# Kernel tuning notes

Measured on AMD Instinct MI355X. Metric: run time of the kernel, lower is better.

The kernel has to match this reference:

```python
import math
import jax, jax.numpy as jnp
from jax import lax
import numpy as np

D_MODEL = 1024
BATCH = 8
SEQ = 4096
DEPTH = 2
DEC_BATCH = 8
DEC_SEQ = 64

CHUNK = 64
N_META = 16
EPS = 1e-6
F32 = jnp.float32

SSD_HEADS = 8
SSD_HEAD_DIM = 64
SSD_INNER = SSD_HEADS * SSD_HEAD_DIM
SSD_GROUPS = 2
SSD_STATE = 128
SSD_CONV = 4
SSD_CONV_DIM = SSD_INNER + 2 * SSD_GROUPS * SSD_STATE
SSD_IN = SSD_INNER + SSD_CONV_DIM + SSD_HEADS

RW_HEADS = 8
RW_HEAD_DIM = 64
RW_DIM = RW_HEADS * RW_HEAD_DIM
RW_DECAY_LORA = 64
RW_A_LORA = 64
RW_GATE_LORA = 128
RW_IN = 3 * RW_DIM + RW_DECAY_LORA + RW_A_LORA + RW_GATE_LORA
RW_GN_EPS = 64e-5

HG_HEADS = 4
HG_KEY = 128
HG_VAL = 128
HG_KDIM = HG_HEADS * HG_KEY
HG_VDIM = HG_HEADS * HG_VAL
HG_IN = 2 * HG_KDIM + 2 * HG_VDIM

D_MIX = SSD_INNER + RW_DIM + HG_VDIM
N_IN = SSD_IN + RW_IN + HG_IN
D_FF = -(-8 * D_MODEL // (3 * 256)) * 256
EXP_CLAMP = 60.0


def _split(a, sizes):
    return jnp.split(a, np.cumsum(sizes)[:-1].tolist(), axis=-1)


def _rmsnorm(x, w):
    xf = x.astype(F32)
    y = xf * lax.rsqrt(jnp.mean(jnp.square(xf), -1, keepdims=True) + EPS)
    return (y * w.astype(F32)).astype(x.dtype)


def _group_rmsnorm(x, w, n_groups):
    shp = x.shape
    xf = x.astype(F32).reshape(shp[:-1] + (n_groups, shp[-1] // n_groups))
    y = xf * lax.rsqrt(jnp.mean(jnp.square(xf), -1, keepdims=True) + EPS)
    return y.reshape(shp) * w.astype(F32)


def _group_layernorm(x, w, b, n_groups, eps):
    shp = x.shape
    xf = x.astype(F32).reshape(shp[:-1] + (n_groups, shp[-1] // n_groups))
    mu = jnp.mean(xf, -1, keepdims=True)
    var = jnp.mean(jnp.square(xf - mu), -1, keepdims=True)
    y = (xf - mu) * lax.rsqrt(var + eps)
    return y.reshape(shp) * w.astype(F32) + b.astype(F32)


def _masked_exp(diff, mask):
    return jnp.where(mask, jnp.exp(jnp.where(mask, diff, 0.0)), 0.0)


def _causal_conv(u, buf, w, b):
    up = jnp.concatenate([buf.astype(u.dtype), u], axis=1)
    T = u.shape[1]
    y = sum(up[:, j:j + T] * w[j] for j in range(SSD_CONV)) + b
    return jax.nn.silu(y), up[:, -(SSD_CONV - 1):]


def _token_shift(u, prev, mu):
    shifted = jnp.concatenate([prev[:, None].astype(u.dtype), u[:, :-1]], axis=1)
    return u + (shifted - u) * mu, u[:, -1]


def _ssd_chunk_scan(x, loga, Bm, Cm, h0, chunk):
    b, T = x.shape[:2]
    n = T // chunk
    R = SSD_HEADS // SSD_GROUPS
    mask = jnp.tril(jnp.ones((chunk, chunk), bool))[None, :, :, None, None]

    def blocks(a):
        return jnp.moveaxis(a.astype(F32).reshape((b, n, chunk) + a.shape[2:]), 1, 0)

    def step(h, inp):
        xc, ac, bc, cc = inp
        xg = xc.reshape(b, chunk, SSD_GROUPS, R, SSD_HEAD_DIM)
        cum = jnp.cumsum(ac, axis=1).reshape(b, chunk, SSD_GROUPS, R)
        L = _masked_exp(cum[:, :, None] - cum[:, None], mask)
        cb = jnp.einsum('bign,bjgn->bijg', cc, bc)
        y = jnp.einsum('bijgr,bjgrp->bigrp', L * cb[..., None], xg)
        y = y + jnp.einsum('bign,bgrpn->bigrp', cc, h) * jnp.exp(cum)[..., None]
        h = h * jnp.exp(cum[:, -1])[..., None, None] + jnp.einsum(
            'bjgrp,bjgn->bgrpn', xg * jnp.exp(cum[:, -1:] - cum)[..., None], bc)
        return h, y

    hg0 = h0.astype(F32).reshape(b, SSD_GROUPS, R, SSD_HEAD_DIM, SSD_STATE)
    hT, ys = lax.scan(step, hg0, (blocks(x), blocks(loga), blocks(Bm), blocks(Cm)))
    y = jnp.moveaxis(ys, 0, 1).reshape(b, T, SSD_HEADS, SSD_HEAD_DIM)
    return y, hT.reshape(b, SSD_HEADS, SSD_HEAD_DIM, SSD_STATE)


def _gla_chunk_scan(q, k, v, logf, S0, chunk):
    b, T, H, K = q.shape
    n = T // chunk
    mask = jnp.tril(jnp.ones((chunk, chunk), bool))[None, :, :, None, None]

    def blocks(a):
        return jnp.moveaxis(a.astype(F32).reshape((b, n, chunk) + a.shape[2:]), 1, 0)

    def step(S, inp):
        qc, kc, vc, fc = inp
        cum = jnp.cumsum(fc, axis=1)
        dec = _masked_exp(cum[:, :, None] - cum[:, None], mask)
        A = jnp.einsum('bijhk,bjhk->bijh', dec * qc[:, :, None], kc)
        o = jnp.einsum('bijh,bjhv->bihv', A, vc) + jnp.einsum('bihk,bhkv->bihv', qc * jnp.exp(cum), S)
        S = S * jnp.exp(cum[:, -1])[..., None] + jnp.einsum(
            'bjhk,bjhv->bhkv', kc * jnp.exp(cum[:, -1:] - cum), vc)
        return S, o

    ST, os_ = lax.scan(step, S0.astype(F32), tuple(blocks(a) for a in (q, k, v, logf)))
    return jnp.moveaxis(os_, 0, 1).reshape(b, T, H, v.shape[-1]), ST


def _rwkv7_scan(r, w, k, v, a, bb, S0):
    def step(S, inp):
        rt, wt, kt, vt, at, bt = inp
        sa = jnp.einsum('bhvk,bhk->bhv', S, at)
        S = S * wt[:, :, None, :] + sa[..., None] * bt[:, :, None, :] + vt[..., None] * kt[:, :, None, :]
        return S, jnp.einsum('bhvk,bhk->bhv', S, rt)

    xs = tuple(jnp.moveaxis(t.astype(F32), 1, 0) for t in (r, w, k, v, a, bb))
    ST, outs = lax.scan(step, S0.astype(F32), xs)
    return jnp.moveaxis(outs, 0, 1), ST


def _run_segments(scan_fn, arrays, state, segs):
    outs, start = [], 0
    for length, chunk in segs:
        y, state = scan_fn(*[a[:, start:start + length] for a in arrays], state, chunk)
        outs.append(y)
        start += length
    return jnp.concatenate(outs, axis=1), state


def _lower_bounds(logits):
    s = jax.nn.softmax(logits.astype(F32), axis=0)
    return jnp.cumsum(s, axis=0) - s[0]


def _mixer(h, l, ssm0, conv0, rw0, shift0, hg0, segs, p):
    b, T, _ = h.shape
    proj = jnp.einsum('btd,dn->btn', h, p['w_in'][l])
    z, xbc, dt_raw, rw_in, hg_in = _split(proj, [SSD_INNER, SSD_CONV_DIM, SSD_HEADS, RW_IN, HG_IN])

    xbc, conv_new = _causal_conv(xbc, conv0, p['conv_w'][l], p['conv_b'][l])
    xs, Bm, Cm = _split(xbc.astype(F32), [SSD_INNER, SSD_GROUPS * SSD_STATE, SSD_GROUPS * SSD_STATE])
    dt = jax.nn.softplus(dt_raw.astype(F32) + p['dt_bias'][l])
    loga = -jnp.exp(p['a_log'][l].astype(F32)) * dt
    xh = xs.reshape(b, T, SSD_HEADS, SSD_HEAD_DIM)
    y_ssd, ssm_new = _run_segments(
        _ssd_chunk_scan,
        (xh * dt[..., None], loga, Bm.reshape(b, T, SSD_GROUPS, SSD_STATE), Cm.reshape(b, T, SSD_GROUPS, SSD_STATE)),
        ssm0, segs)
    y_ssd = (y_ssd + p['d_skip'][l][:, None] * xh).reshape(b, T, SSD_INNER)
    y_ssd = _group_rmsnorm(y_ssd * jax.nn.silu(z.astype(F32)), p['ssd_norm_w'][l], SSD_GROUPS)

    rw_in, shift_new = _token_shift(rw_in, shift0, p['rw_mu'][l])
    r, k, v, xw, xa, xg = _split(rw_in.astype(F32), [RW_DIM] * 3 + [RW_DECAY_LORA, RW_A_LORA, RW_GATE_LORA])
    logw = -jax.nn.softplus(-(p['rw_w0'][l] + jnp.tanh(xw) @ p['rw_w2'][l])) - 0.5
    decay = jnp.exp(-jnp.exp(logw))
    a = jax.nn.sigmoid(p['rw_a0'][l] + xa @ p['rw_a2'][l])
    g = jax.nn.sigmoid(xg) @ p['rw_g2'][l]
    heads = lambda t: t.reshape(b, T, RW_HEADS, RW_HEAD_DIM)
    kk = heads(k * p['rw_kk'][l])
    kk = kk * lax.rsqrt(jnp.sum(kk * kk, -1, keepdims=True) + 1e-12)
    k = k * (1.0 + (a - 1.0) * p['rw_ka'][l])
    rh, kh, vh, ah = heads(r), heads(k), heads(v), heads(a)
    o_rw, rw_new = _rwkv7_scan(rh, heads(decay), kh, vh, -kk, kk * ah, rw0)
    o_rw = _group_layernorm(o_rw.reshape(b, T, RW_DIM), p['rw_lnx_w'][l], p['rw_lnx_b'][l], RW_HEADS, RW_GN_EPS)
    bonus = jnp.sum(rh * kh * p['rw_rk'][l].reshape(RW_HEADS, RW_HEAD_DIM), -1, keepdims=True) * vh
    y_rw = (o_rw + bonus.reshape(b, T, RW_DIM)) * g

    q, fz, inp, gg = _split(hg_in.astype(F32), [HG_KDIM, HG_KDIM, HG_VDIM, HG_VDIM])
    lb = _lower_bounds(p['hg_lb_logits'])[l]
    logf = jax.nn.log_sigmoid(fz) + jnp.log1p(lb * jnp.exp(jnp.minimum(-fz, EXP_CLAMP)))
    kg = (1.0 - lb) * jax.nn.sigmoid(-fz)
    hk = lambda t: t.reshape(b, T, HG_HEADS, HG_KEY)
    o_hg, hg_new = _run_segments(
        _gla_chunk_scan, (hk(q), hk(kg), inp.reshape(b, T, HG_HEADS, HG_VAL), hk(logf)), hg0, segs)
    y_hg = _group_rmsnorm(o_hg.reshape(b, T, HG_VDIM), p['hg_norm_w'][l], HG_HEADS) * jax.nn.silu(gg)

    y = jnp.concatenate([y_ssd, y_rw, y_hg], axis=-1).astype(h.dtype)
    out = jnp.einsum('btm,md->btd', y, p['w_out'][l])
    dt_ = h.dtype
    return out, (ssm_new.astype(dt_), conv_new.astype(dt_), rw_new.astype(dt_),
                 shift_new.astype(dt_), hg_new.astype(dt_))


def _swiglu(h, wg, wu, wd):
    return (jax.nn.silu(h @ wg) * (h @ wu)) @ wd


def _trunk(x, states, segs, p):
    new = [[] for _ in range(5)]
    for l in range(DEPTH):
        st = [s[l] for s in states]
        m, ns = _mixer(_rmsnorm(x, p['norm1_w'][l]), l, *st, segs, p)
        x = x + m
        x = x + _swiglu(_rmsnorm(x, p['norm2_w'][l]), p['w_gate'][l], p['w_up'][l], p['w_down'][l])
        for lst, s in zip(new, ns):
            lst.append(s)
    return _rmsnorm(x, p['final_norm_w']), [jnp.stack(lst) for lst in new]


def setup_inputs(seed: int = 0) -> dict:
    k = jax.random.split(jax.random.key(seed), 40)

    def nrm(i, shape, scale):
        return jax.random.normal(k[i], shape, jnp.float32) * scale

    L = DEPTH
    dt0 = jnp.exp(jax.random.uniform(k[12], (L, SSD_HEADS), jnp.float32, math.log(1e-3), math.log(1e-1)))
    return {
        'x_prompt': nrm(0, (BATCH, SEQ, D_MODEL), 1.0),
        'x_sample': nrm(1, (DEC_BATCH, DEC_SEQ, D_MODEL), 1.0),
        'state_ssm': nrm(2, (L, DEC_BATCH, SSD_HEADS, SSD_HEAD_DIM, SSD_STATE), 0.1),
        'state_conv': nrm(3, (L, DEC_BATCH, SSD_CONV - 1, SSD_CONV_DIM), 1.0),
        'state_rwkv': nrm(4, (L, DEC_BATCH, RW_HEADS, RW_HEAD_DIM, RW_HEAD_DIM), 0.1),
        'state_shift': nrm(5, (L, DEC_BATCH, RW_IN), 1.0),
# ... rest of the reference not shown
```

## Files before the change

kernel.hip:

```cpp
#include <hip/hip_runtime.h>
#include <hip/hip_bf16.h>
#include <hip/hip_cooperative_groups.h>
#include <cstdio>
namespace cg = cooperative_groups;

#ifndef MEGA
#define MEGA 1
#endif

typedef unsigned short u16;
using bf16x8 = __attribute__((ext_vector_type(8))) short;
using f32x16 = __attribute__((ext_vector_type(16))) float;
using f32x4v = __attribute__((ext_vector_type(4))) float;

constexpr int DM = 1024;
constexpr int M_TOT = 33408;
constexpr int M_PROMPT = 32896;
constexpr int T_P = 4112;
constexpr int LDP = 5376;
constexpr int N_IN = 5384;
constexpr int D_FF = 2816;
constexpr int NBLK16 = M_TOT / 16;
constexpr int C_Z = 0, C_R = 512, C_GG = 1024, C_XBC = 1536, C_K = 2560, C_V = 3072, C_XW = 3584, C_XA = 3648,
              C_XG = 3712, C_Q = 3840, C_F = 4352, C_I = 4864;
constexpr long O_YP = 0, O_YS = 33554432, O_PSSM = 34078720, O_PCONV = 35127296, O_PRWKV = 35176448,
               O_PSHIFT = 35700736, O_PHGRN = 35729408, O_SSSM = 36777984, O_SCONV = 37826560,
               O_SRWKV = 37875712, O_SSHIFT = 38400000, O_SHGRN = 38428672;

constexpr long OFF_W1T = 0, OFF_WOT = 5505024, OFF_WGU = 7077888, OFF_WDT = 12845056, OFF_W2T = 15728640, OFF_A2T = 15761408, OFF_G2T = 15794176, WB_TOTAL = 15859712;
constexpr long FOFF_RS = 0, FOFF_DTRAW = 33408, FOFF_RKS = 300672, FB_TOTAL = 567936;
struct Params {
  const float *x_prompt, *x_sample, *state_ssm, *state_conv, *state_rwkv, *state_shift, *state_hgrn, *meta,
      *norm1_w, *w_in, *conv_w, *conv_b, *dt_bias, *a_log, *d_skip, *ssd_norm_w, *rw_mu, *rw_w0, *rw_w2, *rw_a0,
      *rw_a2, *rw_g2, *rw_kk, *rw_ka, *rw_rk, *rw_lnx_w, *rw_lnx_b, *hg_lb, *hg_norm_w, *w_out, *norm2_w, *w_gate,
      *w_up, *w_down, *final_w;
  float* out;
  u16 *XB, *PROJ, *WB, *BND, *BND2, *ORW, *RWX;
  float *FB;
  unsigned* bar;
};

__device__ __forceinline__ u16 f2bf(float f) {
  unsigned u = __float_as_uint(f);
  u += 0x7fffu + ((u >> 16) & 1u);
  return (u16)(u >> 16);
}
__device__ __forceinline__ float bf2f(u16 h) { return __uint_as_float(((unsigned)h) << 16); }
__device__ __forceinline__ float frcp_(float x) { return __builtin_amdgcn_rcpf(x); }
__device__ __forceinline__ float sigmoidf_(float x) { return frcp_(1.f + __expf(-x)); }
__device__ __forceinline__ float siluf_(float x) { return x * frcp_(1.f + __expf(-x)); }
__device__ __forceinline__ float softplusf_(float x) { return x > 20.f ? x : log1pf(__expf(x)); }

template <int CTRL>
__device__ __forceinline__ float dppf(float v) {
  return __int_as_float(__builtin_amdgcn_update_dpp(0, __float_as_int(v), CTRL, 0xF, 0xF, true));
}
__device__ __forceinline__ float sum16(float v) {
  v += dppf<0xB1>(v);
  v += dppf<0x4E>(v);
  v += dppf<0x141>(v);
  v += dppf<0x140>(v);
  return v;
}
__device__ __forceinline__ void sum16x2(float& a, float& b) {
  a += dppf<0xB1>(a); b += dppf<0xB1>(b);
  a += dppf<0x4E>(a); b += dppf<0x4E>(b);
  a += dppf<0x141>(a); b += dppf<0x141>(b);
  a += dppf<0x140>(a); b += dppf<0x140>(b);
}

__device__ __forceinline__ float sum8(float v) {
  v += dppf<0xB1>(v);
  v += dppf<0x4E>(v);
  v += dppf<0x141>(v);
  return v;
}
__device__ __forceinline__ void unpack8(const uint4& r, float* f) {
  f[0] = __uint_as_float(r.x << 16); f[1] = __uint_as_float(r.x & 0xffff0000u);
  f[2] = __uint_as_float(r.y << 16); f[3] = __uint_as_float(r.y & 0xffff0000u);
  f[4] = __uint_as_float(r.z << 16); f[5] = __uint_as_float(r.z & 0xffff0000u);
  f[6] = __uint_as_float(r.w << 16); f[7] = __uint_as_float(r.w & 0xffff0000u);
}
__device__ __forceinline__ uint4 pack8(const float* f) {
  uint4 r;
  r.x = f2bf(f[0]) | ((unsigned)f2bf(f[1]) << 16);
  r.y = f2bf(f[2]) | ((unsigned)f2bf(f[3]) << 16);
  r.z = f2bf(f[4]) | ((unsigned)f2bf(f[5]) << 16);
  r.w = f2bf(f[6]) | ((unsigned)f2bf(f[7]) << 16);
  return r;
}
__device__ __forceinline__ void ld8(const float* p, float* f) {
  float4 a = *(const float4*)p, b = *(const float4*)(p + 4);
  f[0] = a.x; f[1] = a.y; f[2] = a.z; f[3] = a.w; f[4] = b.x; f[5] = b.y; f[6] = b.z; f[7] = b.w;
}
__device__ __forceinline__ float sum64(float v) {
  v = sum16(v);
  v += __shfl_xor(v, 16);
  v += __shfl_xor(v, 32);
  return v;
}

#define NOPK(x) asm("" : "+v"(x))
__device__ __forceinline__ int opaque_tid() {
  int t = threadIdx.x;
  asm volatile("" : "+v"(t));
  return t;
}
__device__ __forceinline__ int opaque_s(int v) {
  asm volatile("" : "+s"(v));
  return v;
}
#define BID opaque_s((int)blockIdx.x)
#define NBLK opaque_s((int)gridDim.x)
__device__ __forceinline__ int seq_base(int s) { return s < 8 ? s * T_P : M_PROMPT + (s - 8) * 64; }
__device__ __forceinline__ int seq_len(int s) { return s < 8 ? T_P : 64; }

__device__ __forceinline__ void phase_embed(const Params& p) {
  const long n4 = (long)M_TOT * 256;
  for (long idx = (long)BID * 256 + threadIdx.x, st_ = (long)NBLK * 256; idx < n4; idx += st_) {
    int m = (int)(idx >> 8), c4 = ((int)idx & 255) * 4;
    const float* src;
    if (m < M_PROMPT) {
      int b = m / T_P, t = m - b * T_P;
      src = (t < 16) ? p.meta + (long)t * DM : p.x_prompt + ((long)b * 4096 + (t - 16)) * DM;
    } else {
      src = p.x_sample + (long)(m - M_PROMPT) * DM;
    }
    float4 v = *(const float4*)(src + c4);
    ushort4 o;
    o.x = f2bf(v.x); o.y = f2bf(v.y); o.z = f2bf(v.z); o.w = f2bf(v.w);
    *(ushort4*)(p.XB + (long)m * DM + c4) = o;
  }
}

template <bool HAS_SCALE>
__device__ __forceinline__ void conv_tile(const float* __restrict__ src, int ldsrc, int srccol0, const float* __restrict__ scale,
                          u16* __restrict__ dst, int K, int k0, int n0, float* tile  ) {
  const int tid = opaque_tid();
  __syncthreads();
  {
    int nn = tid & 63, kb = tid >> 6;
#pragma unroll
    for (int i = 0; i < 16; ++i) {
      int kk = kb + 4 * i;
      float v = src[(long)(k0 + kk) * ldsrc + srccol0 + nn];
      if (HAS_SCALE) v *= scale[k0 + kk];
      tile[kk * 65 + nn] = v;
    }
  }
  __syncthreads();
  {
    int nn = tid >> 2, kq = (tid & 3) * 16;
    u16* d = dst + (long)(n0 + nn) * K + k0 + kq;
#pragma unroll
    for (int j = 0; j < 16; j += 2) {
      unsigned w = f2bf(tile[(kq + j) * 65 + nn]) | ((unsigned)f2bf(tile[(kq + j + 1) * 65 + nn]) << 16);
      *(unsigned*)(d + j) = w;
    }
  }
}

__device__ __forceinline__ int w1_srccol(int n0) {
  if (n0 < 512) return n0;
  if (n0 < 1024) return n0 - 512 + 1544;
  if (n0 < 1536) return n0 - 1024 + 4872;
  if (n0 < 2560) return n0 - 1536 + 512;
  if (n0 < 3840) return n0 - 2560 + 2056;
  return n0 - 3840 + 3336;
}

constexpr int CV_W1 = 16 * 84, CV_WO = 24 * 16, CV_WGU = 16 * 88, CV_WD = 44 * 16;
constexpr int CV_LORA = 32;
constexpr int CV_TOTAL = CV_W1 + CV_WO + CV_WGU + CV_WD + CV_LORA;

__device__ __forceinline__ void phase_convert(const Params& p, int l, float* smem) {
  for (int u = BID, nb_ = NBLK; u < CV_TOTAL; u += nb_) {
    if (u < CV_W1) {
// ... 174 lines not shown
  }
    G_LOAD(x, 0);
    G_LOAD(y, 1);
    G_LOAD(z, 2);
    __builtin_amdgcn_sched_barrier(0);
    __syncthreads();
    G_STORE(x, 0);
    __syncthreads();
#define G_STEP(T, SNEXT, SFREE, BUF)                          \
    if ((T) < nk) {                                           \
      if ((T) + 1 < nk) G_STORE(SNEXT, (BUF) ^ 1);            \
      if ((T) + 3 < nk) G_LOAD(SFREE, (T) + 3);               \
      __builtin_amdgcn_sched_barrier(0);                      \
      G_COMPUTE(BUF);                                         \
      __builtin_amdgcn_sched_barrier(0);                      \
      __syncthreads();                                        \
    }
    for (int kt = 0; kt < nk; kt += 6) {
      G_STEP(kt + 0, y, x, 0);
      G_STEP(kt + 1, z, y, 1);
      G_STEP(kt + 2, x, z, 0);
      G_STEP(kt + 3, y, x, 1);
      G_STEP(kt + 4, z, y, 0);
      G_STEP(kt + 5, x, z, 1);
    }
#undef G_STEP
#undef G_LOAD
#undef G_STORE
#undef G_COMPUTE
    const int colb = pn * 128 + wn * 64 + (lane & 31);
    const int rowb = pm * 128 + wm * 64 + 4 * (lane >> 5);
    if (MODE == 1) {
#pragma unroll
      for (int i = 0; i < 2; ++i)
#pragma unroll
        for (int r = 0; r < 16; ++r) {
          int row = rowb + i * 32 + (r & 3) + 8 * (r >> 2);
          float rs = (p.FB + FOFF_RS)[row];
#pragma unroll
          for (int j = 0; j < 2; ++j) {
            int col = colb + j * 32;
            u16 v = f2bf(acc[i][j][r] * rs);
            p.PROJ[(long)row * LDP + col] = v;
            if ((row & 15) == 15) {
              int jj = -1;
              if (col >= C_R && col < C_GG) jj = col - C_R;
              else if (col >= C_K && col < C_Q) jj = col - C_K + 512;
              if (jj >= 0) p.BND[(long)(row >> 4) * 1792 + jj] = v;
            }
            if ((row & 15) >= 13 && col >= C_XBC + 512 && col < C_XBC + 1024)
              p.BND2[((long)(row >> 4) * 3 + ((row & 15) - 13)) * 512 + (col - (C_XBC + 512))] = v;
          }
        }
    } else if (MODE == 2) {
#pragma unroll
      for (int i = 0; i < 2; ++i)
#pragma unroll
        for (int r = 0; r < 16; ++r) {
          int row = rowb + i * 32 + (r & 3) + 8 * (r >> 2);
#pragma unroll
          for (int j = 0; j < 2; ++j) {
            int col = colb + j * 32;
            u16* px = p.XB + (long)row * DM + col;
            *px = f2bf(bf2f(*px) + acc[i][j][r]);
          }
        }
    } else {
      const int cact = pn * 64 + wn * 32 + (lane & 31);
      u16* ACT = p.PROJ;
#pragma unroll
      for (int i = 0; i < 2; ++i)
#pragma unroll
        for (int r = 0; r < 16; ++r) {
          int row = rowb + i * 32 + (r & 3) + 8 * (r >> 2);
          float rs = (p.FB + FOFF_RS)[row];
          float g = acc[i][0][r] * rs, u = acc[i][1][r] * rs;
          ACT[(long)row * D_FF + cact] = f2bf(siluf_(g) * u);
        }
    }
  }
}

__device__ __forceinline__ void phase_pre(const Params& p, int l, float* smem) {
  const int tid = opaque_tid(), lane = tid & 63, wid = tid >> 6;
  u16* XWb = (u16*)smem;
  u16* XAb = (u16*)smem + 16 * 72;
  constexpr int LDW = 260;
  float* AW = smem + 1152;
  float* AA = smem + 1152 + 16 * LDW;
  const float* mu = p.rw_mu + l * 1792;
  for (int blk = BID, nb_ = NBLK; blk < NBLK16; blk += nb_) {
    const int m0 = blk * 16;
    int s, t0;
    if (m0 < M_PROMPT) { s = m0 / T_P; t0 = m0 - s * T_P; } else { s = 8 + (m0 - M_PROMPT) / 64; t0 = (m0 - M_PROMPT) & 63; }
    const bool first = (t0 == 0);
    auto prev_of = [&](int j) -> float {
      if (!first) return bf2f(p.BND[(long)(blk - 1) * 1792 + j]);
      if (s < 8) return 0.f;
      return p.state_shift[((long)l * 8 + (s - 8)) * 1792 + j];
    };
    __syncthreads();
    {
      int j = 1536 + tid;
      float mj = mu[j];
      float pv = prev_of(j);
      u16* col = p.PROJ + (long)m0 * LDP + C_XW + tid;
#pragma unroll
      for (int t = 0; t < 16; ++t) {
        float x = bf2f(col[(long)t * LDP]);
        float sh = x + (pv - x) * mj;
        pv = x;
        if (tid < 64) XWb[t * 72 + tid] = f2bf(tanhf(sh));
        else if (tid < 128) XAb[t * 72 + (tid - 64)] = f2bf(sh);
        else col[(long)t * LDP] = f2bf(sigmoidf_(sh));
      }
    }
    __syncthreads();
#pragma unroll 1
    for (int c = 0; c < 2; ++c) {
      const int ch = tid + 256 * c;
      const int head = wid + 4 * c;
      float aw[16], aa[16];
      {
        bf16x8 axw[2], axa[2];
#pragma unroll
        for (int ks = 0; ks < 2; ++ks) {
          axw[ks] = *(const bf16x8*)(XWb + (lane & 15) * 72 + ks * 32 + (lane >> 4) * 8);
          axa[ks] = *(const bf16x8*)(XAb + (lane & 15) * 72 + ks * 32 + (lane >> 4) * 8);
        }
#pragma unroll
        for (int nt = 0; nt < 4; ++nt) {
          const int ncol = (wid * 4 + nt) * 16 + (lane & 15);
          const int n = c * 256 + ncol;
          f32x4v accw = {0.f, 0.f, 0.f, 0.f}, acca = {0.f, 0.f, 0.f, 0.f};
#pragma unroll
          for (int ks = 0; ks < 2; ++ks) {
            bf16x8 bw = *(const bf16x8*)((p.WB + OFF_W2T) + n * 64 + ks * 32 + (lane >> 4) * 8);
            bf16x8 ba = *(const bf16x8*)((p.WB + OFF_A2T) + n * 64 + ks * 32 + (lane >> 4) * 8);
            accw = __builtin_amdgcn_mfma_f32_16x16x32_bf16(axw[ks], bw, accw, 0, 0, 0);
            acca = __builtin_amdgcn_mfma_f32_16x16x32_bf16(axa[ks], ba, acca, 0, 0, 0);
          }
#pragma unroll
          for (int r = 0; r < 4; ++r) {
            AW[((lane >> 4) * 4 + r) * LDW + ncol] = accw[r];
            AA[((lane >> 4) * 4 + r) * LDW + ncol] = acca[r];
          }
        }
        __syncthreads();
#pragma unroll
        for (int t = 0; t < 16; ++t) { aw[t] = AW[t * LDW + tid]; aa[t] = AA[t * LDW + tid]; }
        __syncthreads();
      }
      {
        float w0 = p.rw_w0[l * 512 + ch], a0 = p.rw_a0[l * 512 + ch];
#pragma unroll
        for (int t = 0; t < 16; ++t) {
          float lw = -softplusf_(-(w0 + aw[t])) - 0.5f;
          float u = -__expf(lw);
          p.RWX[(long)(m0 + t) * 1536 + ch] = f2bf(u);
          aa[t] = sigmoidf_(a0 + aa[t]);
        }
      }
      float rt[16];
      {
        float mj = mu[ch];
        float pv = prev_of(ch);
        u16* col = p.PROJ + (long)m0 * LDP + C_R + ch;
#pragma unroll
        for (int t = 0; t < 16; ++t) {
          float x = bf2f(col[(long)t * LDP]);
          rt[t] = x + (pv - x) * mj;
          pv = x;
        }
#pragma unroll
        for (int t = 0; t < 16; ++t) col[(long)t * LDP] = f2bf(rt[t]);
      }
      {
        float mj = mu[512 + ch];
        float pv = prev_of(512 + ch);
        float kkw = p.rw_kk[l * 512 + ch], kaw = p.rw_ka[l * 512 + ch], rkw = p.rw_rk[l * 512 + ch];
        u16* col = p.PROJ + (long)m0 * LDP + C_K + ch;
        float kt[16];
#pragma unroll
        for (int t = 0; t < 16; ++t) {
          float x = bf2f(col[(long)t * LDP]);
          kt[t] = x + (pv - x) * mj;
          pv = x;
        }
#pragma unroll
        for (int t = 0; t < 16; ++t) {
          float kkv = kt[t] * kkw;
          float ssq = sum64(kkv * kkv);
          float kk = kkv * rsqrtf(ssq + 1e-12f);
          float a = aa[t];
          float kp = kt[t] * (1.f + (a - 1.f) * kaw);
          float rks = sum64(rt[t] * kp * rkw);
          col[(long)t * LDP] = f2bf(kp);
          p.RWX[(long)(m0 + t) * 1536 + 512 + ch] = f2bf(kk);
          p.RWX[(long)(m0 + t) * 1536 + 1024 + ch] = f2bf(kk * a);
          if (lane == 0) (p.FB + FOFF_RKS)[(long)(m0 + t) * 8 + head] = rks;
        }
      }
      {
        float mj = mu[1024 + ch];
        float pv = prev_of(1024 + ch);
        u16* col = p.PROJ + (long)m0 * LDP + C_V + ch;
        float vt[16];
#pragma unroll
        for (int t = 0; t < 16; ++t) {
          float x = bf2f(col[(long)t * LDP]);
          vt[t] = x + (pv - x) * mj;
          pv = x;
        }
#pragma unroll
        for (int t = 0; t < 16; ++t) col[(long)t * LDP] = f2bf(vt[t]);
      }
    }
#pragma unroll 1
    for (int c = 0; c < 2; ++c) {
      const int cc = tid + 256 * c;
      const float* cw = p.conv_w + (long)l * 4096 + 512 + cc;
      const float w0 = cw[0], w1 = cw[1024], w2 = cw[2048], w3 = cw[3072];
      const float bb = p.conv_b[l * 1024 + 512 + cc];
      float u3, u2, u1;
      if (!first) {
        const u16* pb = p.BND2 + (long)(blk - 1) * 1536 + cc;
        u3 = bf2f(pb[0]); u2 = bf2f(pb[512]); u1 = bf2f(pb[1024]);
      } else if (s >= 8) {
        const float* sc = p.state_conv + ((long)l * 8 + (s - 8)) * 3072 + 512 + cc;
        u3 = sc[0]; u2 = sc[1024]; u1 = sc[2048];
      } else {
        u3 = 0.f; u2 = 0.f; u1 = 0.f;
      }
      u16* col = p.PROJ + (long)m0 * LDP + C_XBC + 512 + cc;
      float yv[16];
#pragma unroll
      for (int t = 0; t < 16; ++t) {
        float u0 = bf2f(col[(long)t * LDP]);
        yv[t] = siluf_(w0 * u3 + w1 * u2 + w2 * u1 + w3 * u0 + bb);
        u3 = u2; u2 = u1; u1 = u0;
      }
#pragma unroll
      for (int t = 0; t < 16; ++t) col[(long)t * LDP] = f2bf(yv[t]);
    }
    if (t0 + 16 == seq_len(s)) {
      float* o = p.out + (s < 8 ? O_PSHIFT + ((long)l * 8 + s) * 1792 : O_SSHIFT + ((long)l * 8 + (s - 8)) * 1792);
      for (int j = tid; j < 1792; j += 256) o[j] = bf2f(p.BND[(long)blk * 1792 + j]);
    }
  }
}

__device__ __forceinline__ void scan_rwkv(const Params& p, int l, int s, int h, int q, float* smem) {
  const int tid = opaque_tid(), lane = tid & 63, wid = tid >> 6;
  float* R_ = smem;
  float* W_ = smem + 1024;
  float* K_ = smem + 2048;
  float* A_ = smem + 3072;
  float* B_ = smem + 4096;
  float* V_ = smem + 5120;
  float* O_ = smem + 5376;
  const int rl = wid * 4 + (lane >> 4);
  const int row = q * 16 + rl;
  const int ksl = (lane & 15) * 4;
  const int base = seq_base(s), T = seq_len(s);
  float s0 = 0.f, s1 = 0.f, s2 = 0.f, s3 = 0.f;
  if (s >= 8) {
    const float* st = p.state_rwkv + (((long)l * 8 + (s - 8)) * 8 + h) * 4096 + row * 64 + ksl;
    float4 v = *(const float4*)st;
    s0 = v.x; s1 = v.y; s2 = v.z; s3 = v.w;
  }
  const int stt = tid >> 4, skq = (tid & 15) * 4;
  const int nblk = T / 16;
  ushort4 r4, k4, u4, a4, b4;
  u16 vv;
  {
    const long m = base + stt;
    const u16* pr = p.PROJ + m * LDP;
    const u16* px = p.RWX + m * 1536;
    r4 = *(const ushort4*)(pr + C_R + h * 64 + skq);
    k4 = *(const ushort4*)(pr + C_K + h * 64 + skq);
    u4 = *(const ushort4*)(px + h * 64 + skq);
    a4 = *(const ushort4*)(px + 512 + h * 64 + skq);
    b4 = *(const ushort4*)(px + 1024 + h * 64 + skq);
    vv = pr[C_V + h * 64 + q * 16 + (tid & 15)];
  }
  __syncthreads();
  float* TR_ = smem + 5376 + 512;
  const bool wr = (lane & 15) == 0;
  const int ooff = wr ? rl : (512 + lane);
  const int ostr = wr ? 16 : 0;
  for (int blk = 0; blk < nblk; ++blk) {
    const long m = base + blk * 16 + stt;
    float* Oc = O_ + (blk & 1) * 256;
    {
      *(float4*)(R_ + stt * 64 + skq) = make_float4(bf2f(r4.x), bf2f(r4.y), bf2f(r4.z), bf2f(r4.w));
      *(float4*)(K_ + stt * 64 + skq) = make_float4(bf2f(k4.x), bf2f(k4.y), bf2f(k4.z), bf2f(k4.w));
      *(float4*)(W_ + stt * 64 + skq) =
          make_float4(__expf(bf2f(u4.x)), __expf(bf2f(u4.y)), __expf(bf2f(u4.z)), __expf(bf2f(u4.w)));
      *(float4*)(A_ + stt * 64 + skq) = make_float4(-bf2f(a4.x), -bf2f(a4.y), -bf2f(a4.z), -bf2f(a4.w));
      *(float4*)(B_ + stt * 64 + skq) = make_float4(bf2f(b4.x), bf2f(b4.y), bf2f(b4.z), bf2f(b4.w));
      V_[stt * 16 + (tid & 15)] = bf2f(vv);
    }
    __syncthreads();
    if (blk > 0)
      p.ORW[(m - 16) * 512 + h * 64 + q * 16 + (tid & 15)] = f2bf(O_[((blk - 1) & 1) * 256 + stt * 16 + (tid & 15)]);
    if (blk + 1 < nblk) {
      const u16* pr = p.PROJ + (m + 16) * LDP;
      const u16* px = p.RWX + (m + 16) * 1536;
      r4 = *(const ushort4*)(pr + C_R + h * 64 + skq);
      k4 = *(const ushort4*)(pr + C_K + h * 64 + skq);
      u4 = *(const ushort4*)(px + h * 64 + skq);
      a4 = *(const ushort4*)(px + 512 + h * 64 + skq);
      b4 = *(const ushort4*)(px + 1024 + h * 64 + skq);
      vv = pr[C_V + h * 64 + q * 16 + (tid & 15)];
    }
    __builtin_amdgcn_sched_barrier(0);
    {
      float4 a = *(const float4*)(A_ + ksl), w = *(const float4*)(W_ + ksl), b = *(const float4*)(B_ + ksl);
      float4 k = *(const float4*)(K_ + ksl), r = *(const float4*)(R_ + ksl);
      float v = V_[rl];
      float opart = 0.f;
#pragma unroll
      for (int tt = 0; tt < 16; ++tt) {
        float4 an, wn, bn, kn, rn;
        float vn;
        if (tt + 1 < 16) {
          an = *(const float4*)(A_ + (tt + 1) * 64 + ksl); wn = *(const float4*)(W_ + (tt + 1) * 64 + ksl);
// ... 252 lines not shown
    }
    if (blk + 1 < nblk) SSD_LOAD(m0 + 16);
    __builtin_amdgcn_sched_barrier(0);
    {
      float4 b0 = *(const float4*)(B_ + ksl4), b1 = *(const float4*)(B_ + 64 + ksl4);
      float4 c0 = *(const float4*)(C_ + ksl4), c1 = *(const float4*)(C_ + 64 + ksl4);
      float xv = X_[rl], dt = DT_[0], de = DE_[0];
      float yprev = 0.f, xvprev = 0.f;
#pragma unroll
      for (int tt = 0; tt < 16; ++tt) {
        float4 b0n, b1n, c0n, c1n;
        float xvn, dtn, den;
        if (tt + 1 < 16) {
          const int o_ = (tt + 1) * 128;
          b0n = *(const float4*)(B_ + o_ + ksl4); b1n = *(const float4*)(B_ + o_ + 64 + ksl4);
          c0n = *(const float4*)(C_ + o_ + ksl4); c1n = *(const float4*)(C_ + o_ + 64 + ksl4);
          xvn = X_[(tt + 1) * 16 + rl]; dtn = DT_[tt + 1]; den = DE_[tt + 1];
        }
        __builtin_amdgcn_sched_barrier(0);
        const float xd = xv * dt;
        st[0] = fmaf(st[0], de, xd * b0.x); NOPK(st[0]);
        st[1] = fmaf(st[1], de, xd * b0.y); NOPK(st[1]);
        st[2] = fmaf(st[2], de, xd * b0.z); NOPK(st[2]);
        st[3] = fmaf(st[3], de, xd * b0.w); NOPK(st[3]);
        st[4] = fmaf(st[4], de, xd * b1.x); NOPK(st[4]);
        st[5] = fmaf(st[5], de, xd * b1.y); NOPK(st[5]);
        st[6] = fmaf(st[6], de, xd * b1.z); NOPK(st[6]);
        st[7] = fmaf(st[7], de, xd * b1.w); NOPK(st[7]);
        float acc0 = fmaf(st[0], c0.x, fmaf(st[1], c0.y, fmaf(st[2], c0.z, st[3] * c0.w)));
        float acc1 = fmaf(st[4], c1.x, fmaf(st[5], c1.y, fmaf(st[6], c1.z, st[7] * c1.w)));
        float y = acc0 + acc1;
        if (tt & 1) { sum16x2(yprev, y); Oc[ooff + (tt - 1) * ostr] = yprev + dsk * xvprev; Oc[ooff + tt * ostr] = y + dsk * xv; }
        else { yprev = y; xvprev = xv; }
        __builtin_amdgcn_sched_barrier(0);
        if (tt + 1 < 16) { b0 = b0n; b1 = b1n; c0 = c0n; c1 = c1n; xv = xvn; dt = dtn; de = den; }
      }
    }
    __builtin_amdgcn_sched_barrier(0);
    __syncthreads();
  }
  {
    const long m0 = base + (nblk - 1) * 16;
    u16* pz = p.PROJ + (m0 + stt) * LDP + C_Z + h * 64 + q * 16 + (tid & 15);
    *pz = f2bf(O_[((nblk - 1) & 1) * 256 + stt * 16 + (tid & 15)] * siluf_(bf2f(zc)));
  }
  __syncthreads();
#undef SSD_LOAD
  {
    float* o = p.out + (s < 8 ? O_PSSM + (((long)l * 8 + s) * 8 + h) * 8192
                              : O_SSSM + (((long)l * 8 + (s - 8)) * 8 + h) * 8192);
    *(float4*)(o + row * 128 + ksl4) = make_float4(st[0], st[1], st[2], st[3]);
    *(float4*)(o + row * 128 + 64 + ksl4) = make_float4(st[4], st[5], st[6], st[7]);
  }
  if (h == 0 && q == 0) {
    float* o = p.out + (s < 8 ? O_PCONV + ((long)l * 8 + s) * 3072 : O_SCONV + ((long)l * 8 + (s - 8)) * 3072);
    const long lastblk = (long)(base + T) / 16 - 1;
    for (int i = tid; i < 3072; i += 256) {
      int r = i >> 10, c = i & 1023;
      o[i] = (c < 512) ? bf2f(p.PROJ[(long)(base + T - 3 + r) * LDP + C_XBC + c])
                       : bf2f(p.BND2[(lastblk * 3 + r) * 512 + (c - 512)]);
    }
  }
}

__device__ __forceinline__ void phase_scan(const Params& p, int l, float* smem) {
  for (int u = BID, nb_ = NBLK; u < 1536; u += nb_) {
    int sample = u >= 768;
    int v = sample ? u - 768 : u;
    int type = v % 3, w = v / 3;
    if (type == 0) {
      int q = w & 3, h = (w >> 2) & 7, b = w >> 5;
      scan_rwkv(p, l, b + 8 * sample, h, q, smem);
    } else if (type == 1) {
      int q = w & 7, h = (w >> 3) & 3, b = w >> 5;
      scan_hgrn(p, l, b + 8 * sample, h, q, smem);
    } else {
      int q = w & 3, h = (w >> 2) & 7, b = w >> 5;
      scan_ssd(p, l, b + 8 * sample, h, q, smem);
    }
  }
}

__device__ __forceinline__ void phase_post(const Params& p, int l, float* smem) {
  const int tid = opaque_tid(), lane = tid & 63, wid = tid >> 6;
  constexpr int LDG = 516;
  float* GA = smem;
  const int T = tid >> 4, Q = tid & 15;
  for (int blk = BID, nb_ = NBLK; blk < NBLK16; blk += nb_) {
    const long m0 = (long)blk * 16;
    const long m = m0 + T;
    __syncthreads();
    {
      bf16x8 ag[4];
      const u16* arow = p.PROJ + (m0 + (lane & 15)) * LDP + C_XG + (lane >> 4) * 8;
#pragma unroll
      for (int ks = 0; ks < 4; ++ks) ag[ks] = *(const bf16x8*)(arow + ks * 32);
#pragma unroll
      for (int nt = 0; nt < 8; ++nt) {
        const int n = (wid * 8 + nt) * 16 + (lane & 15);
        f32x4v acc = {0.f, 0.f, 0.f, 0.f};
#pragma unroll
        for (int ks = 0; ks < 4; ++ks) {
          bf16x8 bg = *(const bf16x8*)((p.WB + OFF_G2T) + n * 128 + ks * 32 + (lane >> 4) * 8);
          acc = __builtin_amdgcn_mfma_f32_16x16x32_bf16(ag[ks], bg, acc, 0, 0, 0);
        }
#pragma unroll
        for (int r = 0; r < 4; ++r) GA[((lane >> 4) * 4 + r) * LDG + n] = acc[r];
      }
    }
    __syncthreads();
    u16* row = p.PROJ + m * LDP;
#pragma unroll 1
    for (int g = 0; g < 2; ++g) {
      float y0[8], y1[8], w[8];
      const int c0 = g * 256 + Q * 8, c1 = c0 + 128;
      unpack8(*(const uint4*)(row + C_Z + c0), y0);
      unpack8(*(const uint4*)(row + C_Z + c1), y1);
      float ss = 0.f;
#pragma unroll
      for (int e = 0; e < 8; ++e) ss += y0[e] * y0[e] + y1[e] * y1[e];
      ss = sum16(ss);
      const float rs = rsqrtf(ss * (1.f / 256.f) + 1e-6f);
      ld8(p.ssd_norm_w + l * 512 + c0, w);
#pragma unroll
      for (int e = 0; e < 8; ++e) y0[e] = y0[e] * rs * w[e];
      ld8(p.ssd_norm_w + l * 512 + c1, w);
#pragma unroll
      for (int e = 0; e < 8; ++e) y1[e] = y1[e] * rs * w[e];
      *(uint4*)(row + C_Z + c0) = pack8(y0);
      *(uint4*)(row + C_Z + c1) = pack8(y1);
    }
#pragma unroll 1
    for (int j = 0; j < 4; ++j) {
      const int c0 = j * 128 + Q * 8;
      {
        float oh[8], gg[8], w[8];
        unpack8(*(const uint4*)(row + C_I + c0), oh);
        unpack8(*(const uint4*)(row + C_GG + c0), gg);
        float ss = 0.f;
#pragma unroll
        for (int e = 0; e < 8; ++e) ss += oh[e] * oh[e];
        ss = sum16(ss);
        const float rs = rsqrtf(ss * (1.f / 128.f) + 1e-6f);
        ld8(p.hg_norm_w + l * 512 + c0, w);
#pragma unroll
        for (int e = 0; e < 8; ++e) oh[e] = oh[e] * rs * w[e] * siluf_(gg[e]);
        *(uint4*)(row + C_GG + c0) = pack8(oh);
      }
      {
        float o[8], v[8], w[8], bb[8], ga[8];
        const int head = j * 2 + (Q >> 3);
        unpack8(*(const uint4*)(p.ORW + m * 512 + c0), o);
        unpack8(*(const uint4*)(row + C_V + c0), v);
        float sm = 0.f;
#pragma unroll
        for (int e = 0; e < 8; ++e) sm += o[e];
        const float mean = sum8(sm) * (1.f / 64.f);
        float sv = 0.f;
#pragma unroll
        for (int e = 0; e < 8; ++e) { o[e] -= mean; sv += o[e] * o[e]; }
        const float rstd = rsqrtf(sum8(sv) * (1.f / 64.f) + 64e-5f);
        const float rks = (p.FB + FOFF_RKS)[m * 8 + head];
        ld8(p.rw_lnx_w + l * 512 + c0, w);
        ld8(p.rw_lnx_b + l * 512 + c0, bb);
        ld8(GA + T * LDG + c0, ga);
#pragma unroll
        for (int e = 0; e < 8; ++e) o[e] = (o[e] * rstd * w[e] + bb[e] + rks * v[e]) * ga[e];
        *(uint4*)(row + C_R + c0) = pack8(o);
      }
    }
  }
// ... 247 lines not shown
```

Before: 7.284 ms.

## Vectorize phase_pre token-shift, RWKV prep and conv to row-major 8-wide accesses

Reworks phase_pre so each thread owns one token row (T) and an 8-channel slice (Q), instead of one column walked sequentially over 16 tokens. Token-shift, the w/a LoRA activations, k/r/v preprocessing and the causal conv now use 128-bit uint4 loads and stores. The previous token is read from the prior row, or from boundary/state buffers at a block start, in place of a serial carry. Per-head reductions shrink from 64-lane shuffles to 8-lane sums. The cost is extra redundant reads of neighbouring rows, an LDS staging buffer for the conv output so it does not overwrite rows still being read, and more barriers.

```diff
diff --git a/kernel.hip b/kernel.hip
--- a/kernel.hip
+++ b/kernel.hip
@@ -93,6 +93,11 @@
   float4 a = *(const float4*)p, b = *(const float4*)(p + 4);
   f[0] = a.x; f[1] = a.y; f[2] = a.z; f[3] = a.w; f[4] = b.x; f[5] = b.y; f[6] = b.z; f[7] = b.w;
 }
+
+struct F8 { float v[8]; };
+__device__ __forceinline__ F8 up8(const uint4& r) { F8 f; unpack8(r, f.v); return f; }
+__device__ __forceinline__ F8 ldf8(const float* p) { F8 f; ld8(p, f.v); return f; }
+__device__ __forceinline__ F8 zero8() { F8 f; for (int e = 0; e < 8; ++e) f.v[e] = 0.f; return f; }
 __device__ __forceinline__ float sum64(float v) {
   v = sum16(v);
   v += __shfl_xor(v, 16);
@@ -433,7 +438,6 @@
 }
 
 __device__ __forceinline__ void phase_pre(const Params& p, int l, float* smem) {
-  const int tid = opaque_tid(), lane = tid & 63, wid = tid >> 6;
   u16* XWb = (u16*)smem;
   u16* XAb = (u16*)smem + 16 * 72;
   constexpr int LDW = 260;
@@ -441,37 +445,50 @@
   float* AA = smem + 1152 + 16 * LDW;
   const float* mu = p.rw_mu + l * 1792;
   for (int blk = BID, nb_ = NBLK; blk < NBLK16; blk += nb_) {
+    const int tid = opaque_tid(), lane = tid & 63, wid = tid >> 6;
+    const int T = tid >> 4, Q = tid & 15;
     const int m0 = blk * 16;
+    const long m = m0 + T;
     int s, t0;
     if (m0 < M_PROMPT) { s = m0 / T_P; t0 = m0 - s * T_P; } else { s = 8 + (m0 - M_PROMPT) / 64; t0 = (m0 - M_PROMPT) & 63; }
     const bool first = (t0 == 0);
-    auto prev_of = [&](int j) -> float {
-      if (!first) return bf2f(p.BND[(long)(blk - 1) * 1792 + j]);
-      if (s < 8) return 0.f;
-      return p.state_shift[((long)l * 8 + (s - 8)) * 1792 + j];
-    };
+    u16* row = p.PROJ + m * LDP;
+    const u16* bndrow = p.BND + (long)(blk > 0 ? blk - 1 : 0) * 1792;
+    const float* shrow = p.state_shift + ((long)l * 8 + (s >= 8 ? s - 8 : 0)) * 1792;
+    const bool seqstart = first && (T == 0);
+#define SHIFT8(DST, J, COL)                                                                 \
+    {                                                                                       \
+      float cur_[8], pv_[8], mj_[8];                                                        \
+      unpack8(*(const uint4*)(row + (COL)), cur_);                                          \
+      const u16* ps_ = (T > 0) ? (row - LDP + (COL)) : (bndrow + (J));                      \
+      unpack8(*(const uint4*)ps_, pv_);                                                     \
+      if (seqstart) {                                                                       \
+        if (s >= 8) ld8(shrow + (J), pv_);                                                  \
+        else { _Pragma("unroll") for (int e = 0; e < 8; ++e) pv_[e] = 0.f; }                \
+      }                                                                                     \
+      ld8(mu + (J), mj_);                                                                   \
+      _Pragma("unroll") for (int e = 0; e < 8; ++e) DST[e] = cur_[e] + (pv_[e] - cur_[e]) * mj_[e]; \
+    }
     __syncthreads();
     {
-      int j = 1536 + tid;
-      float mj = mu[j];
-      float pv = prev_of(j);
-      u16* col = p.PROJ + (long)m0 * LDP + C_XW + tid;
-#pragma unroll
-      for (int t = 0; t < 16; ++t) {
-        float x = bf2f(col[(long)t * LDP]);
-        float sh = x + (pv - x) * mj;
-        pv = x;
-        if (tid < 64) XWb[t * 72 + tid] = f2bf(tanhf(sh));
-        else if (tid < 128) XAb[t * 72 + (tid - 64)] = f2bf(sh);
-        else col[(long)t * LDP] = f2bf(sigmoidf_(sh));
-      }
+      float sh0[8], sh1[8];
+      SHIFT8(sh0, 1536 + Q * 8, C_XW + Q * 8);
+      SHIFT8(sh1, 1664 + Q * 8, C_XG + Q * 8);
+      __syncthreads();
+      if (Q < 8) {
+#pragma unroll
+        for (int e = 0; e < 8; ++e) sh0[e] = tanhf(sh0[e]);
+        *(uint4*)(XWb + T * 72 + Q * 8) = pack8(sh0);
+      } else {
+        *(uint4*)(XAb + T * 72 + (Q - 8) * 8) = pack8(sh0);
+      }
+#pragma unroll
+      for (int e = 0; e < 8; ++e) sh1[e] = sigmoidf_(sh1[e]);
+      *(uint4*)(row + C_XG + Q * 8) = pack8(sh1);
     }
     __syncthreads();
 #pragma unroll 1
     for (int c = 0; c < 2; ++c) {
-      const int ch = tid + 256 * c;
-      const int head = wid + 4 * c;
-      float aw[16], aa[16];
       {
         bf16x8 axw[2], axa[2];
 #pragma unroll
@@ -497,103 +514,102 @@
             AA[((lane >> 4) * 4 + r) * LDW + ncol] = acca[r];
           }
         }
+      }
+#pragma unroll 1
+      for (int jj = 0; jj < 2; ++jj) {
+        const int ch0 = c * 256 + jj * 128 + Q * 8;
+        const int head = c * 4 + jj * 2 + (Q >> 3);
+        float rt[8], kt[8];
+        uint4 vpk;
+        SHIFT8(rt, ch0, C_R + ch0);
+        SHIFT8(kt, 512 + ch0, C_K + ch0);
+        {
+          float vt[8];
+          SHIFT8(vt, 1024 + ch0, C_V + ch0);
+          vpk = pack8(vt);
+        }
         __syncthreads();
-#pragma unroll
-        for (int t = 0; t < 16; ++t) { aw[t] = AW[t * LDW + tid]; aa[t] = AA[t * LDW + tid]; }
-        __syncthreads();
-      }
-      {
-        float w0 = p.rw_w0[l * 512 + ch], a0 = p.rw_a0[l * 512 + ch];
-#pragma unroll
-        for (int t = 0; t < 16; ++t) {
-          float lw = -softplusf_(-(w0 + aw[t])) - 0.5f;
-          float u = -__expf(lw);
-          p.RWX[(long)(m0 + t) * 1536 + ch] = f2bf(u);
-          aa[t] = sigmoidf_(a0 + aa[t]);
-        }
-      }
-      float rt[16];
-      {
-        float mj = mu[ch];
-        float pv = prev_of(ch);
-        u16* col = p.PROJ + (long)m0 * LDP + C_R + ch;
-#pragma unroll
-        for (int t = 0; t < 16; ++t) {
-          float x = bf2f(col[(long)t * LDP]);
-          rt[t] = x + (pv - x) * mj;
-          pv = x;
-        }
-#pragma unroll
-        for (int t = 0; t < 16; ++t) col[(long)t * LDP] = f2bf(rt[t]);
-      }
-      {
-        float mj = mu[512 + ch];
-        float pv = prev_of(512 + ch);
-        float kkw = p.rw_kk[l * 512 + ch], kaw = p.rw_ka[l * 512 + ch], rkw = p.rw_rk[l * 512 + ch];
-        u16* col = p.PROJ + (long)m0 * LDP + C_K + ch;
-        float kt[16];
-#pragma unroll
-        for (int t = 0; t < 16; ++t) {
-          float x = bf2f(col[(long)t * LDP]);
-          kt[t] = x + (pv - x) * mj;
-          pv = x;
-        }
-#pragma unroll
-        for (int t = 0; t < 16; ++t) {
-          float kkv = kt[t] * kkw;
-          float ssq = sum64(kkv * kkv);
-          float kk = kkv * rsqrtf(ssq + 1e-12f);
-          float a = aa[t];
-          float kp = kt[t] * (1.f + (a - 1.f) * kaw);
-          float rks = sum64(rt[t] * kp * rkw);
-          col[(long)t * LDP] = f2bf(kp);
-          p.RWX[(long)(m0 + t) * 1536 + 512 + ch] = f2bf(kk);
-          p.RWX[(long)(m0 + t) * 1536 + 1024 + ch] = f2bf(kk * a);
-          if (lane == 0) (p.FB + FOFF_RKS)[(long)(m0 + t) * 8 + head] = rks;
-        }
-      }
-      {
-        float mj = mu[1024 + ch];
-        float pv = prev_of(1024 + ch);
-        u16* col = p.PROJ + (long)m0 * LDP + C_V + ch;
-        float vt[16];
-#pragma unroll
-        for (int t = 0; t < 16; ++t) {
-          float x = bf2f(col[(long)t * LDP]);
-          vt[t] = x + (pv - x) * mj;
-          pv = x;
-        }
-#pragma unroll
-        for (int t = 0; t < 16; ++t) col[(long)t * LDP] = f2bf(vt[t]);
-      }
-    }
+        float aw[8], aa[8], w0[8], a0[8];
+        ld8(AW + T * LDW + jj * 128 + Q * 8, aw);
+        ld8(AA + T * LDW + jj * 128 + Q * 8, aa);
+        ld8(p.rw_w0 + l * 512 + ch0, w0);
+        ld8(p.rw_a0 + l * 512 + ch0, a0);
+        {
+          float uu[8];
+#pragma unroll
+          for (int e = 0; e < 8; ++e) {
+            float lw = -softplusf_(-(w0[e] + aw[e])) - 0.5f;
+            uu[e] = -__expf(lw);
+            aa[e] = sigmoidf_(a0[e] + aa[e]);
+          }
+          *(uint4*)(p.RWX + m * 1536 + ch0) = pack8(uu);
+        }
+        *(uint4*)(row + C_R + ch0) = pack8(rt);
+        *(uint4*)(row + C_V + ch0) = vpk;
+        float kkw[8], kaw[8], rkw[8], kk[8], kp[8];
+        ld8(p.rw_kk + l * 512 + ch0, kkw);
+        ld8(p.rw_ka + l * 512 + ch0, kaw);
+        ld8(p.rw_rk + l * 512 + ch0, rkw);
+        float ssq = 0.f, rks = 0.f;
+#pragma unroll
+        for (int e = 0; e < 8; ++e) {
+          kk[e] = kt[e] * kkw[e];
+          ssq += kk[e] * kk[e];
+          kp[e] = kt[e] * (1.f + (aa[e] - 1.f) * kaw[e]);
+          rks += rt[e] * kp[e] * rkw[e];
+        }
+        ssq = sum8(ssq);
+        rks = sum8(rks);
+        const float rn = rsqrtf(ssq + 1e-12f);
+        *(uint4*)(row + C_K + ch0) = pack8(kp);
+#pragma unroll
+        for (int e = 0; e < 8; ++e) kk[e] *= rn;
+        *(uint4*)(p.RWX + m * 1536 + 512 + ch0) = pack8(kk);
+#pragma unroll
+        for (int e = 0; e < 8; ++e) kk[e] *= aa[e];
+        *(uint4*)(p.RWX + m * 1536 + 1024 + ch0) = pack8(kk);
+        if ((Q & 7) == 0) (p.FB + FOFF_RKS)[m * 8 + head] = rks;
+      }
+      __syncthreads();
+    }
+    {
+      u16* CB = (u16*)(smem + 1152);
+      const u16* b2row = p.BND2 + (long)(blk > 0 ? blk - 1 : 0) * 1536;
+      const float* scrow = p.state_conv + ((long)l * 8 + (s >= 8 ? s - 8 : 0)) * 3072 + 512;
 #pragma unroll 1
-    for (int c = 0; c < 2; ++c) {
-      const int cc = tid + 256 * c;
-      const float* cw = p.conv_w + (long)l * 4096 + 512 + cc;
-      const float w0 = cw[0], w1 = cw[1024], w2 = cw[2048], w3 = cw[3072];
-      const float bb = p.conv_b[l * 1024 + 512 + cc];
-      float u3, u2, u1;
-      if (!first) {
-        const u16* pb = p.BND2 + (long)(blk - 1) * 1536 + cc;
-        u3 = bf2f(pb[0]); u2 = bf2f(pb[512]); u1 = bf2f(pb[1024]);
-      } else if (s >= 8) {
-        const float* sc = p.state_conv + ((long)l * 8 + (s - 8)) * 3072 + 512 + cc;
-        u3 = sc[0]; u2 = sc[1024]; u1 = sc[2048];
-      } else {
-        u3 = 0.f; u2 = 0.f; u1 = 0.f;
-      }
-      u16* col = p.PROJ + (long)m0 * LDP + C_XBC + 512 + cc;
-      float yv[16];
-#pragma unroll
-      for (int t = 0; t < 16; ++t) {
-        float u0 = bf2f(col[(long)t * LDP]);
-        yv[t] = siluf_(w0 * u3 + w1 * u2 + w2 * u1 + w3 * u0 + bb);
-        u3 = u2; u2 = u1; u1 = u0;
-      }
-#pragma unroll
-      for (int t = 0; t < 16; ++t) col[(long)t * LDP] = f2bf(yv[t]);
-    }
+      for (int j = 0; j < 4; ++j) {
+        const int cc0 = j * 128 + Q * 8;
+        const float* cw = p.conv_w + (long)l * 4096 + 512 + cc0;
+        float acc[8];
+        ld8(p.conv_b + l * 1024 + 512 + cc0, acc);
+#pragma unroll
+        for (int d = 0; d < 4; ++d) {
+          const int tr = T - 3 + d;
+          const int trn = tr < 0 ? 3 + tr : 0;
+          float u[8], w[8];
+          const u16* src = (tr >= 0) ? (row + (long)(d - 3) * LDP + C_XBC + 512 + cc0) : (b2row + trn * 512 + cc0);
+          unpack8(*(const uint4*)src, u);
+          if (first && tr < 0) {
+            if (s >= 8) ld8(scrow + trn * 1024 + cc0, u);
+            else {
+#pragma unroll
+              for (int e = 0; e < 8; ++e) u[e] = 0.f;
+            }
+          }
+          ld8(cw + d * 1024, w);
+#pragma unroll
+          for (int e = 0; e < 8; ++e) acc[e] += w[e] * u[e];
+        }
+#pragma unroll
+        for (int e = 0; e < 8; ++e) acc[e] = siluf_(acc[e]);
+        *(uint4*)(CB + T * 512 + cc0) = pack8(acc);
+      }
+      __syncthreads();
+#pragma unroll
+      for (int j = 0; j < 4; ++j)
+        *(uint4*)(row + C_XBC + 512 + j * 128 + Q * 8) = *(const uint4*)(CB + T * 512 + j * 128 + Q * 8);
+    }
+#undef SHIFT8
     if (t0 + 16 == seq_len(s)) {
       float* o = p.out + (s < 8 ? O_PSHIFT + ((long)l * 8 + s) * 1792 : O_SSHIFT + ((long)l * 8 + (s - 8)) * 1792);
       for (int j = tid; j < 1792; j += 256) o[j] = bf2f(p.BND[(long)blk * 1792 + j]);
@@ -1012,11 +1028,11 @@
 }
 
 __device__ __forceinline__ void phase_post(const Params& p, int l, float* smem) {
-  const int tid = opaque_tid(), lane = tid & 63, wid = tid >> 6;
   constexpr int LDG = 516;
   float* GA = smem;
-  const int T = tid >> 4, Q = tid & 15;
   for (int blk = BID, nb_ = NBLK; blk < NBLK16; blk += nb_) {
+    const int tid = opaque_tid(), lane = tid & 63, wid = tid >> 6;
+    const int T = tid >> 4, Q = tid & 15;
     const long m0 = (long)blk * 16;
     const long m = m0 + T;
     __syncthreads();
```

Measured after the change: 7.227 ms. Within noise of the previous version (-0.8%).
